# Optimization experiments

Measured on AMD Instinct MI355X. Metric: run time of the kernel, lower is better.

## Reference

```python
"""Interleaved hybrid diffusion backbone over latent tokens with an un-noised context prefix.

Inputs:
  x      (BATCH, SEQ, D_MODEL)     noisy latent tokens, flattened grid (row = t // GRID_W, col = t % GRID_W)
  c      (BATCH, D_MODEL)          per-sample conditioning vector (timestep + pooled condition)
  ctx    (BATCH, CTX_LEN, D_MODEL) context tokens (no grid, no position)
  c_ctx  (D_MODEL,)                learned constant modulation vector for context tokens
  plus per-layer weights (leading axis = layer or mixer-instance index).
Output:
  latent stream (BATCH, SEQ, D_MODEL) after DEPTH layers.

Layer i uses token mixer (i mod 3): 0 = differential attention, 1 = grouped 2-D Fourier mixing,
2 = multi-scale centred pooling; every layer then applies a squared-ReLU MLP. Each sub-layer is
sandwich-normalised (RMSNorm before and after) with adaLN shift/scale/gate.
"""
import math
import jax, jax.numpy as jnp
from jax import lax

D_MODEL = 2048
BATCH = 4
SEQ = 2048
DEPTH = 4

GRID_W = 64
CTX_LEN = 256
N_MIXERS = 3
N_HEADS = 16
HEAD_DIM = 64
V_HEAD_DIM = 2 * HEAD_DIM
ROPE_BASE = 10000.0
AXIS_ROT = HEAD_DIM // 2
Q_BLOCK = 128
SUBLN_EPS = 1e-5
N_FFT_GROUPS = 4
POOL_WINDOWS = (2, 4, 8, 16)
N_POOL_GROUPS = len(POOL_WINDOWS)
D_FF = 4 * D_MODEL
NORM_EPS = 1e-6
N_MOD = 6
N_A = len(range(0, DEPTH, N_MIXERS))
N_B = len(range(1, DEPTH, N_MIXERS))
N_C = len(range(2, DEPTH, N_MIXERS))


F32 = jnp.float32


def rmsnorm(x, g, eps=NORM_EPS):
    x32 = x.astype(F32)
    y = x32 * lax.rsqrt(jnp.mean(x32 * x32, axis=-1, keepdims=True) + eps)
    return y.astype(x.dtype) * g


def ada_mod(cond, w, b):
    m = jax.nn.silu(cond) @ w + b
    m = m.reshape(m.shape[:-1] + (N_MOD, 1, D_MODEL))
    return [m[..., k, :, :] for k in range(N_MOD)]


def axial_rope_tables(seq_len):
    rows = seq_len // GRID_W
    row = jnp.repeat(jnp.arange(rows), GRID_W).astype(F32)
    col = jnp.tile(jnp.arange(GRID_W), rows).astype(F32)
    n_freq = AXIS_ROT // 2
    inv = 1.0 / (ROPE_BASE ** (jnp.arange(n_freq, dtype=F32) / n_freq))
    ang = jnp.stack([row[:, None] * inv, col[:, None] * inv], axis=1)
    return jnp.cos(ang), jnp.sin(ang)


def apply_axial_rope(x, cos, sin):
    xs = x.reshape(x.shape[:-1] + (2, 2, AXIS_ROT // 2))
    a = xs[..., 0, :]
    b = xs[..., 1, :]
    cs = cos[None, :, None, None].astype(x.dtype)
    sn = sin[None, :, None, None].astype(x.dtype)
    out = jnp.stack([a * cs - b * sn, a * sn + b * cs], axis=-2)
    return out.reshape(x.shape)


def diff_attention(ul, uc, cos, sin, w_qkv, w_o, lq1, lk1, lq2, lk2, g_subln, lambda_init, with_ctx_out):
    B, L, _ = ul.shape

    def proj(u):
        q, k, v = jnp.split(u @ w_qkv, 3, axis=-1)
        sh = u.shape[:2]
        return (q.reshape(sh + (N_HEADS, 2, HEAD_DIM)),
                k.reshape(sh + (N_HEADS, 2, HEAD_DIM)),
                v.reshape(sh + (N_HEADS, V_HEAD_DIM)))

    ql, kl, vl = proj(ul)
    qc, kc, vc = proj(uc)
    ql = apply_axial_rope(ql, cos, sin)
    kl = apply_axial_rope(kl, cos, sin)
    lam = (jnp.exp(jnp.sum(lq1.astype(F32) * lk1.astype(F32)))
           - jnp.exp(jnp.sum(lq2.astype(F32) * lk2.astype(F32))) + lambda_init)
    scale = 1.0 / math.sqrt(HEAD_DIM)

    def attend(q, k, v):
        s = jnp.einsum('bqhcd,bkhcd->bhcqk', q, k).astype(F32) * scale
        p = jax.nn.softmax(s, axis=-1)
        a = (p[:, :, 0] - lam * p[:, :, 1]).astype(v.dtype)
        return jnp.einsum('bhqk,bkhe->bqhe', a, v)

    k_all = jnp.concatenate([kl, kc], axis=1)
    v_all = jnp.concatenate([vl, vc], axis=1)
    nb = L // Q_BLOCK
    qb = ql.reshape(B, nb, Q_BLOCK, N_HEADS, 2, HEAD_DIM).swapaxes(0, 1)
    ol = lax.map(lambda q: attend(q, k_all, v_all), qb)
    ol = ol.swapaxes(0, 1).reshape(B, L, N_HEADS, V_HEAD_DIM)

    def finish(o):
        o = rmsnorm(o, g_subln, SUBLN_EPS) * (1.0 - lambda_init)
        return o.reshape(o.shape[:2] + (N_HEADS * V_HEAD_DIM,)) @ w_o

    yl = finish(ol)
    yc = finish(attend(qc, kc, vc)) if with_ctx_out else None
    return yl, yc


def fourier_mix(u, w_out):
    B, L, D = u.shape
    ug = u.reshape(B, L, N_FFT_GROUPS, D // N_FFT_GROUPS).astype(F32)
    f = jnp.fft.fft2(ug, axes=(1, 3), norm='ortho').real
    return f.astype(u.dtype).reshape(B, L, D) @ w_out


def pool_mix(u, w_pool, pool_scale):
    L = u.shape[1]
    cg = D_MODEL // N_POOL_GROUPS
    t = jnp.arange(L)
    outs = []
    for g, w in enumerate(POOL_WINDOWS):
        ug = u[..., g * cg:(g + 1) * cg]
        cs = jnp.cumsum(ug.astype(F32), axis=1)
        cs = jnp.concatenate([jnp.zeros_like(cs[:, :1]), cs], axis=1)
        lo = jnp.clip(t - w // 2, 0, L)
        hi = jnp.clip(t - w // 2 + w, 0, L)
        cnt = (hi - lo).astype(F32)[None, :, None]
        mean = (jnp.take(cs, hi, axis=1) - jnp.take(cs, lo, axis=1)) / cnt
        outs.append((mean.astype(u.dtype) - ug) @ w_pool[g])
    return jnp.concatenate(outs, axis=-1) * pool_scale


def sq_relu_mlp(u, w1, w2):
    h = jax.nn.relu(u @ w1)
    return (h * h) @ w2


def setup_inputs(seed: int = 0) -> dict:
    key = jax.random.key(seed)
    ks = jax.random.split(key, 24)
    D = D_MODEL
    cg = D // N_POOL_GROUPS
    nrm = lambda k, shape, s: jax.random.normal(k, shape, F32) * s
    return {
        'x': nrm(ks[0], (BATCH, SEQ, D), 1.0),
        'c': nrm(ks[1], (BATCH, D), 1.0),
        'ctx': nrm(ks[2], (BATCH, CTX_LEN, D), 1.0),
        'c_ctx': nrm(ks[3], (D,), 1.0),
        'w_mod': nrm(ks[4], (DEPTH, D, N_MOD * D), 0.5 * D ** -0.5),
        'b_mod': nrm(ks[5], (DEPTH, N_MOD * D), 0.01),
        'g_mix_pre': 1.0 + nrm(ks[6], (DEPTH, D), 0.02),
        'g_mix_post': 1.0 + nrm(ks[7], (DEPTH, D), 0.02),
        'g_mlp_pre': 1.0 + nrm(ks[8], (DEPTH, D), 0.02),
        'g_mlp_post': 1.0 + nrm(ks[9], (DEPTH, D), 0.02),
        'w_qkv': nrm(ks[10], (N_A, D, 3 * D), D ** -0.5),
        'w_attn_out': nrm(ks[11], (N_A, N_HEADS * V_HEAD_DIM, D), (N_HEADS * V_HEAD_DIM) ** -0.5),
        'lambda_q1': nrm(ks[12], (N_A, HEAD_DIM), 0.1),
        'lambda_k1': nrm(ks[13], (N_A, HEAD_DIM), 0.1),
        'lambda_q2': nrm(ks[14], (N_A, HEAD_DIM), 0.1),
        'lambda_k2': nrm(ks[15], (N_A, HEAD_DIM), 0.1),
        'g_subln': 1.0 + nrm(ks[16], (N_A, V_HEAD_DIM), 0.02),
        'w_fourier_out': nrm(ks[17], (N_B, D, D), D ** -0.5),
        'w_pool': nrm(ks[18], (N_C, N_POOL_GROUPS, cg, cg), cg ** -0.5),
        'pool_scale': 1.0 + nrm(ks[19], (N_C, D), 0.1),
        'w_mlp_in': nrm(ks[20], (DEPTH, D, D_FF), D ** -0.5),
        'w_mlp_out': nrm(ks[21], (DEPTH, D_FF, D), D_FF ** -0.5),
    }


def reference(x, c, ctx, c_ctx, w_mod, b_mod, g_mix_pre, g_mix_post, g_mlp_pre, g_mlp_post,
              w_qkv, w_attn_out, lambda_q1, lambda_k1, lambda_q2, lambda_k2, g_subln,
              w_fourier_out, w_pool, pool_scale, w_mlp_in, w_mlp_out):
    xl, xc = x, ctx
    cos, sin = axial_rope_tables(xl.shape[1])
    ia = ib = ic = 0
    for i in range(DEPTH):
        last = i == DEPTH - 1
        kind = i % N_MIXERS
        need_ctx_in = (not last) or kind == 0
        sh1, sc1, gt1, sh2, sc2, gt2 = ada_mod(c, w_mod[i], b_mod[i])
        csh1, csc1, cgt1, csh2, csc2, cgt2 = ada_mod(c_ctx, w_mod[i], b_mod[i])

        ul = rmsnorm(xl, g_mix_pre[i]) * (1.0 + sc1) + sh1
        uc = rmsnorm(xc, g_mix_pre[i]) * (1.0 + csc1) + csh1 if need_ctx_in else None
        if kind == 0:
            lambda_init = 0.8 - 0.6 * math.exp(-0.3 * i)
            yl, yc = diff_attention(ul, uc, cos, sin, w_qkv[ia], w_attn_out[ia],
                                    lambda_q1[ia], lambda_k1[ia], lambda_q2[ia], lambda_k2[ia],
                                    g_subln[ia], lambda_init, not last)
            ia += 1
        elif kind == 1:
            yl = fourier_mix(ul, w_fourier_out[ib])
            yc = None if last else fourier_mix(uc, w_fourier_out[ib])
            ib += 1
        else:
            yl = pool_mix(ul, w_pool[ic], pool_scale[ic])
            yc = None if last else pool_mix(uc, w_pool[ic], pool_scale[ic])
            ic += 1
        xl = xl + gt1 * rmsnorm(yl, g_mix_post[i])

        vl = rmsnorm(xl, g_mlp_pre[i]) * (1.0 + sc2) + sh2
        xl = xl + gt2 * rmsnorm(sq_relu_mlp(vl, w_mlp_in[i], w_mlp_out[i]), g_mlp_post[i])

        if not last:
            xc = xc + cgt1 * rmsnorm(yc, g_mix_post[i])
            vc = rmsnorm(xc, g_mlp_pre[i]) * (1.0 + csc2) + csh2
            xc = xc + cgt2 * rmsnorm(sq_relu_mlp(vc, w_mlp_in[i], w_mlp_out[i]), g_mlp_post[i])
    return xl
```

## Files before the change

kernel.hip:

```cpp
#include <hip/hip_runtime.h>
#include <cstdio>
#include <cstdint>
#include <cmath>

#define PROBE_QKV 1
#define PROBE_FA 1
#define PROBE_FB 1
#define PROBE_MIX 1
#define PROBE_W1 1
#define PROBE_W2 1
#define PROBE_BAR 1
#define PROBE_ATT 1
#define PROBE_PRO 1
#define PROBE_THIN 1
#ifndef MK_MULTI
#define MK_MULTI 0
#endif

#define LAS __attribute__((address_space(3)))
#define GAS __attribute__((address_space(1)))
typedef unsigned short bf16_t;
typedef short bf16x8 __attribute__((ext_vector_type(8)));
typedef short s16x4 __attribute__((ext_vector_type(4)));
typedef float f32x4 __attribute__((ext_vector_type(4)));
// ... 424 lines not shown
        SB();
        {   s16x4 loA, hhA, loB, hhB, loC, hhC; float sum = 0.f;
            ATT_LDV(0, loA, hhA); ATT_LDV(1, loB, hhB); SB();
#define ATT_E(i, LOc, HHc, LOn, HHn) do { if ((i) + 2 < 16) ATT_LDV((i) + 2, LOn, HHn); SB(); \
            o[0][(i) & 3] = __builtin_amdgcn_mfma_f32_32x32x16_bf16(ATT_PA(pw0, (i) >> 2), ATT_VF(LOc, HHc), o[0][(i) & 3], 0, 0, 0); SB(); ATT_SMB(ta, tb, i, m1, sum, pw1); SB(); } while (0)
            ATT_E(0, loA, hhA, loC, hhC); ATT_E(1, loB, hhB, loA, hhA); ATT_E(2, loC, hhC, loB, hhB);
            ATT_E(3, loA, hhA, loC, hhC); ATT_E(4, loB, hhB, loA, hhA); ATT_E(5, loC, hhC, loB, hhB);
            ATT_E(6, loA, hhA, loC, hhC); ATT_E(7, loB, hhB, loA, hhA); ATT_E(8, loC, hhC, loB, hhB);
            ATT_E(9, loA, hhA, loC, hhC); ATT_E(10, loB, hhB, loA, hhA); ATT_E(11, loC, hhC, loB, hhB);
            ATT_E(12, loA, hhA, loC, hhC); ATT_E(13, loB, hhB, loA, hhA); ATT_E(14, loC, hhC, loB, hhB);
            ATT_E(15, loA, hhA, loC, hhC);
#undef ATT_E
            l1 += sum; }
#pragma unroll
        for (int ks = 0; ks < 4; ++ks) {
            s16x4 lo[4], hh[4];
#pragma unroll
            for (int d = 0; d < 4; ++d) ATT_LDV(4 * ks + d, lo[d], hh[d]);
#pragma unroll
            for (int d = 0; d < 4; ++d) o[1][d] = __builtin_amdgcn_mfma_f32_32x32x16_bf16(ATT_PA(pw1, ks), ATT_VF(lo[d], hh[d]), o[1][d], 0, 0, 0);
            SB();
        }
        asm volatile("s_waitcnt vmcnt(0)" ::: "memory");
        __syncthreads();
    }
#undef ATT_SMB
#undef ATT_SMA
#undef ATT_LDQK
#undef ATT_LDV
#undef ATT_VF
#undef ATT_PA
#undef SB
#undef ATT_GROW
#undef ATT_DMA
    l0 = half_sum(l0); l1 = half_sum(l1);
    const bool ok = SAFE || !__any(!(l0 > 7.9e-31f && l0 < 1.26e30f && l1 > 7.9e-31f && l1 < 1.26e30f));
    if (hi == 0) { wsf[r32] = 1.0f / l0; wsf[32 + r32] = P.lam / l1; }
    float ss[16];
#pragma unroll
    for (int r = 0; r < 16; ++r) ss[r] = 0.f;
#pragma unroll
    for (int g4 = 0; g4 < 4; ++g4) { const f32x4 a4 = *(const LAS f32x4*)(wsf + 8 * g4 + 4 * hi), b4 = *(const LAS f32x4*)(wsf + 32 + 8 * g4 + 4 * hi);
#pragma unroll
        for (int d = 0; d < 4; ++d)
#pragma unroll
            for (int e = 0; e < 4; ++e) { const float v = o[0][d][4 * g4 + e] * a4[e] - o[1][d][4 * g4 + e] * b4[e]; o[0][d][4 * g4 + e] = v; ss[4 * g4 + e] += v * v; } }
#pragma unroll
    for (int r = 0; r < 16; ++r) {
        float v = ss[r];
#pragma unroll
        for (int s = 1; s < 32; s <<= 1) v += __shfl_xor(v, s);
        ss[r] = (1.0f / sqrtf(v * (1.0f / 128.0f) + SUBLN_EPS)) * P.post;
    }
    bf16_t* Ow = P.O + (size_t)(q0 + wid * 32) * D + h * 128 + r32;
#pragma unroll
    for (int d = 0; d < 4; ++d) { const float gs = P.gsub[32 * d + r32];
#pragma unroll
        for (int r = 0; r < 16; ++r) { const int row = (r & 3) + 8 * (r >> 2) + 4 * hi; const float v = o[0][d][r] * ss[r] * gs;
            Ow[(size_t)row * D + 32 * d] = (bf16_t)(cvt_pk_bf16(v, 0.f) & 0xffffu); } }
    __syncthreads();
    return ok;
}
__device__ __forceinline__ void unit_checked(LAS unsigned char* lds, const Args& P, int b, int h, int q0, int nlat, int tid) {
    volatile LAS unsigned* flag = (volatile LAS unsigned*)(lds + MISC_OFF) + 16;
    const bool ok = unit<false>(lds, P, b, h, q0, nlat, tid);
    if (!ok && (tid & 63) == 0) *flag = 1u;
    __syncthreads();
    const unsigned f = *flag;
    __syncthreads();
    if (f) { if (tid == 0) *flag = 0u; (void)unit<true>(lds, P, b, h, q0, nlat, tid); }
}
}

struct ThinArgs {
    const float* xin_lat; const float* xin_ctx;
    const bf16_t* y;
    float* xout_lat; float* xout_ctx;
    const float* g_post; const float* gate;
    bf16_t* uout;
    const float* g_pre; const float* sc; const float* sh;
    const float* yc; int nslab;
    int nrows;
};
__device__ __forceinline__ void thin_phase(const ThinArgs& T, int gw, int ngw, int lane) {
#pragma unroll 1
    for (int row = gw; row < T.nrows; row += ngw) {
        const int mrow = row < ML ? (row >> 11) : 4;
        const float* xr = row < ML ? T.xin_lat + (size_t)row * D : T.xin_ctx + (size_t)(row - ML) * D;
        f32x4 xv[8];
#pragma unroll
        for (int j = 0; j < 8; ++j) xv[j] = *(const f32x4*)(xr + 256 * j + 4 * lane);
        if (T.y) {
            f32x4 yv[8]; float s = 0.f;
            if (row >= ML && T.nslab > 0) {
                const float* yr = T.yc + (size_t)(row - ML) * D;
#pragma unroll
                for (int j = 0; j < 8; ++j) yv[j] = *(const f32x4*)(yr + 256 * j + 4 * lane);
#pragma unroll 1
                for (int sl = 1; sl < T.nslab; ++sl) { yr += (size_t)MC * D;
#pragma unroll
                    for (int j = 0; j < 8; ++j) yv[j] = yv[j] + *(const f32x4*)(yr + 256 * j + 4 * lane); }
            } else {
                const bf16_t* yr = T.y + (size_t)row * D;
#pragma unroll
                for (int j = 0; j < 8; ++j) { const u32x2 v = *(const u32x2*)(yr + 256 * j + 4 * lane);
                    yv[j][0] = __uint_as_float(v.x << 16); yv[j][1] = __uint_as_float(v.x & 0xffff0000u); yv[j][2] = __uint_as_float(v.y << 16); yv[j][3] = __uint_as_float(v.y & 0xffff0000u); }
            }
#pragma unroll
            for (int j = 0; j < 8; ++j) s += (yv[j][0] * yv[j][0] + yv[j][1] * yv[j][1]) + (yv[j][2] * yv[j][2] + yv[j][3] * yv[j][3]);
            const float rs = 1.0f / sqrtf(wave_sum(s) * (1.0f / D) + NORM_EPS);
            const float* gt = T.gate + (size_t)mrow * MODROW;
#pragma unroll
            for (int j = 0; j < 8; ++j) { const f32x4 g = *(const f32x4*)(T.g_post + 256 * j + 4 * lane), a = *(const f32x4*)(gt + 256 * j + 4 * lane); xv[j] = xv[j] + a * ((yv[j] * rs) * g); }
            float* xo = row < ML ? (T.xout_lat ? T.xout_lat + (size_t)row * D : nullptr) : (T.xout_ctx ? T.xout_ctx + (size_t)(row - ML) * D : nullptr);
            if (xo) {
#pragma unroll
                for (int j = 0; j < 8; ++j) *(f32x4*)(xo + 256 * j + 4 * lane) = xv[j]; }
        }
        if (T.uout) {
            float s = 0.f;
#pragma unroll
            for (int j = 0; j < 8; ++j) s += (xv[j][0] * xv[j][0] + xv[j][1] * xv[j][1]) + (xv[j][2] * xv[j][2] + xv[j][3] * xv[j][3]);
            const float rs = 1.0f / sqrtf(wave_sum(s) * (1.0f / D) + NORM_EPS);
            const float* scp = T.sc + (size_t)mrow * MODROW; const float* shp = T.sh + (size_t)mrow * MODROW;
            bf16_t* uo = T.uout + (size_t)row * D;
#pragma unroll
            for (int j = 0; j < 8; ++j) { const f32x4 g = *(const f32x4*)(T.g_pre + 256 * j + 4 * lane), a = *(const f32x4*)(scp + 256 * j + 4 * lane), c = *(const f32x4*)(shp + 256 * j + 4 * lane);
                const f32x4 u = ((xv[j] * rs) * g) * (a + 1.0f) + c;
                u32x2 w; w.x = cvt_pk_bf16(u[0], u[1]); w.y = cvt_pk_bf16(u[2], u[3]); *(u32x2*)(uo + 256 * j + 4 * lane) = w; }
        }
    }
}
__device__ __forceinline__ void pool_phase(const bf16_t* U, bf16_t* Dm, int nrows, int gw, int ngw, int lane) {
    for (int row = gw; row < nrows; row += ngw) {
        int base, t, Ls;
        if (row < ML) { base = row & ~2047; t = row & 2047; Ls = SEQ; } else { const int i = row - ML; base = ML + (i & ~255); t = i & 255; Ls = CL; }
#pragma unroll
        for (int j = 0; j < 8; ++j) {
            const int w = 2 << (j >> 1); int lo = t - (w >> 1), hi = lo + w; lo = lo < 0 ? 0 : lo; hi = hi > Ls ? Ls : hi;
            const bf16_t* p = U + (size_t)base * D + 256 * j + 4 * lane;
            f32x4 s = {0.f, 0.f, 0.f, 0.f};
            for (int tt = lo; tt < hi; ++tt) { const u32x2 v = *(const u32x2*)(p + (size_t)tt * D);
                s[0] += __uint_as_float(v.x << 16); s[1] += __uint_as_float(v.x & 0xffff0000u); s[2] += __uint_as_float(v.y << 16); s[3] += __uint_as_float(v.y & 0xffff0000u); }
            const u32x2 cv = *(const u32x2*)(p + (size_t)t * D);
            const float inv = 1.0f / (float)(hi - lo);
            f32x4 d; d[0] = s[0] * inv - __uint_as_float(cv.x << 16); d[1] = s[1] * inv - __uint_as_float(cv.x & 0xffff0000u); d[2] = s[2] * inv - __uint_as_float(cv.y << 16); d[3] = s[3] * inv - __uint_as_float(cv.y & 0xffff0000u);
            u32x2 o; o.x = cvt_pk_bf16(d[0], d[1]); o.y = cvt_pk_bf16(d[2], d[3]);
            *(u32x2*)(Dm + (size_t)row * D + 256 * j + 4 * lane) = o;
        }
    }
}

struct TrDesc { const float* src; bf16_t* dst; int N, K; int perm; };
__device__ __forceinline__ void tr_load(const TrDesc& d, f32x4 (&v)[16], int lane) {
    const int kq = lane >> 4, n4 = lane & 15;
#pragma unroll
    for (int i = 0; i < 16; ++i) v[i] = __builtin_nontemporal_load((const f32x4*)(d.src + (size_t)(4 * i + kq) * d.N + 4 * n4));
}
__device__ __forceinline__ void tr_store(const TrDesc& d, const f32x4 (&v)[16], LAS float* scr, int lane) {
    const int kq = lane >> 4, n4 = lane & 15;
#pragma unroll
    for (int i = 0; i < 16; ++i) { LAS float* s = scr + (4 * i + kq) * 65 + 4 * n4; s[0] = v[i][0]; s[1] = v[i][1]; s[2] = v[i][2]; s[3] = v[i][3]; }
    asm volatile("s_waitcnt lgkmcnt(0)" ::: "memory");
    const int c = lane & 7;
#pragma unroll
    for (int j = 0; j < 8; ++j) { const int n = (lane >> 3) + 8 * j; int sc = n;
        if (d.perm) { const int jj = n >> 1, which = n & 1, ax = jj >> 4, f = jj & 15; sc = ax * 32 + which * 16 + f; }
        const LAS float* s = scr + (8 * c) * 65 + sc;
        u32x4 o; o.x = cvt_pk_bf16(s[0 * 65], s[1 * 65]); o.y = cvt_pk_bf16(s[2 * 65], s[3 * 65]); o.z = cvt_pk_bf16(s[4 * 65], s[5 * 65]); o.w = cvt_pk_bf16(s[6 * 65], s[7 * 65]);
        *(u32x4*)(d.dst + (size_t)n * d.K + 8 * c) = o; }
    asm volatile("s_waitcnt lgkmcnt(0)" ::: "memory");
}

struct Params {
    const float* in[22];
    float* out; unsigned char* ws;
    float lam_init0, lam_init3;
    int ph_lo, ph_hi;
};

template <int PART>
__device__ __forceinline__ void prologue(const Params& P, LAS unsigned char* lds, int tid, int wave, int lane, int vcu, int G) {
    unsigned char* ws = P.ws;
    const float* c_in = P.in[1]; const float* cctx = P.in[3]; const float* w_mod = P.in[4]; const float* b_mod = P.in[5];
    LAS float* sil = (LAS float*)lds;
    LAS float* red = (LAS float*)(lds + 65536);
    for (int i = tid; i < 5 * D; i += NTHR) { const int r = i / D, k = i % D; const float x = r < 4 ? c_in[r * D + k] : cctx[k]; sil[k * 8 + r] = x / (1.0f + __expf(-x)); }
    __syncthreads();
    float* mod = (float*)(ws + WS_MOD);
    for (int item = (PART == 1 ? 192 : 0) + blockIdx.x; item < (PART == 0 ? 192 : 4 * 192); item += G) {
        const int l = item / 192, col = (item % 192) * 64 + lane;
        const float* W = w_mod + (size_t)l * D * MODROW + col;
        float a0 = 0.f, a1 = 0.f, a2 = 0.f, a3 = 0.f, a4 = 0.f;
        const int k0 = wave * 256;
        for (int kk = 0; kk < 256; kk += 32) {
            float w[32];
#pragma unroll
            for (int j = 0; j < 32; ++j) w[j] = __builtin_nontemporal_load(W + (size_t)(k0 + kk + j) * MODROW);
#pragma unroll
            for (int j = 0; j < 32; ++j) { const f32x4 s4 = *(const LAS f32x4*)(sil + (k0 + kk + j) * 8); const float s5 = sil[(k0 + kk + j) * 8 + 4];
                a0 += s4[0] * w[j]; a1 += s4[1] * w[j]; a2 += s4[2] * w[j]; a3 += s4[3] * w[j]; a4 += s5 * w[j]; }
        }
        red[(wave * 5 + 0) * 64 + lane] = a0; red[(wave * 5 + 1) * 64 + lane] = a1; red[(wave * 5 + 2) * 64 + lane] = a2; red[(wave * 5 + 3) * 64 + lane] = a3; red[(wave * 5 + 4) * 64 + lane] = a4;
        __syncthreads();
        if (wave < 5) { float s = b_mod[l * MODROW + col];
#pragma unroll
            for (int w8 = 0; w8 < 8; ++w8) s += red[(w8 * 5 + wave) * 64 + lane];
            mod[((size_t)l * 5 + wave) * MODROW + col] = s; }
        __syncthreads();
    }
    LAS float* scr = (LAS float*)(lds + wave * 16640);
    const int gw = vcu * NWAVES + wave, NGW = G * NWAVES;
    bf16_t* Wqkv = (bf16_t*)(ws + WS_WQKV); bf16_t* Wo = (bf16_t*)(ws + WS_WO); bf16_t* Wf = (bf16_t*)(ws + WS_WF); bf16_t* Wp = (bf16_t*)(ws + WS_WPOOL);
    bf16_t* W1 = (bf16_t*)(ws + WS_W1); bf16_t* W2 = (bf16_t*)(ws + WS_W2);
// ... 38 lines not shown
                u32x4 o; o.x = cvt_pk_bf16(vals[0], vals[1]); o.y = cvt_pk_bf16(vals[2], vals[3]); o.z = cvt_pk_bf16(vals[4], vals[5]); o.w = cvt_pk_bf16(vals[6], vals[7]); *(u32x4*)dst = o; continue; }
            r -= C_T1;
            if (r < C_A2) { row = r / 512; col0 = (r % 512) * 8; dst = A2 + (size_t)row * 4096 + col0; N = 2048; scale = 0.022097086912079608f; }
            else { r -= C_A2; row = r / 64; col0 = (r % 64) * 8; dst = A2C + (size_t)row * 512 + col0; N = 256; scale = 0.0625f; }
            (void)ncol; (void)negsin;
            { const int cs = col0 / N, n0 = col0 % N; float vals[8];
#pragma unroll
              for (int e = 0; e < 8; ++e) { const int idx = (row * (n0 + e)) & (N - 1); const float a = (float)idx * (2.0f / (float)N); vals[e] = (cs ? -sinpif(a) : cospif(a)) * scale; }
              u32x4 o; o.x = cvt_pk_bf16(vals[0], vals[1]); o.y = cvt_pk_bf16(vals[2], vals[3]); o.z = cvt_pk_bf16(vals[4], vals[5]); o.w = cvt_pk_bf16(vals[6], vals[7]); *(u32x4*)dst = o; }
        }
    }
}

struct Ctx { LAS unsigned char* lds; int tid, lane, wave, G, bx, vcu, gw, NGW; };
#if MK_MULTI
#define GRID_BAR() do { } while (0)
#else
#define GRID_BAR() xcd_barrier(bar)
#endif
#define PH_BEGIN(k) if ((k) >= P.ph_lo && (k) < P.ph_hi) {
#define PH_END(k)   if ((k) + 1 < P.ph_hi) { GRID_BAR(); for (int rb_ = 1; rb_ < PROBE_BAR; ++rb_) GRID_BAR(); } }
#define WSP(T, off) ((T*)(P.ws + (off)))

template <int L, int PH0>
__device__ __forceinline__ void layer(const Params& P, const Ctx& C, const XcdBarrier& bar) {
    constexpr int kind = L % 3; constexpr bool lastl = (L == 3);
    constexpr int Mact = lastl ? ML : MT;
    constexpr int NMIX = (kind == 2) ? 1 : 2;
    LAS unsigned char* lds = C.lds;
    if constexpr (kind == 0) {
        constexpr int ia = L / 3;
        PH_BEGIN(PH0)
        { pg8::Sched S{}; S.A = (const char*)WSP(bf16_t, WS_U); S.B = (const char*)(WSP(bf16_t, WS_WQKV) + (size_t)ia * 3 * D * D); S.lda = D * 2; S.ldb = D * 2; S.nt = D / 64;
          S.nM = MT / 256; S.nN = 3 * D / 256; S.ngroups = 1; S.a_g = 0; S.b_g = 0; S.G = C.G; S.c = C.bx;
          pg8::EpiQKV E{WSP(bf16_t, WS_Q), WSP(const float, WS_ROPE)};
          _Pragma("unroll") for (int rep_ = 0; rep_ < PROBE_QKV; ++rep_) { int tid_ = C.tid; if (rep_) { __builtin_amdgcn_sched_barrier(0); __syncthreads(); asm volatile("" : "+v"(tid_)); __builtin_amdgcn_sched_barrier(0); } pg8::gemm_phase(lds, S, E, tid_); } }
        PH_END(PH0)
        PH_BEGIN(PH0 + 1)
        { const float* lq1 = P.in[12] + ia * 64; const float* lk1 = P.in[13] + ia * 64; const float* lq2 = P.in[14] + ia * 64; const float* lk2 = P.in[15] + ia * 64;
          const float d1 = wave_sum(lq1[C.lane] * lk1[C.lane]), d2 = wave_sum(lq2[C.lane] * lk2[C.lane]);
          const float li = (L == 0) ? P.lam_init0 : P.lam_init3;
          att::Args A{WSP(bf16_t, WS_Q), WSP(bf16_t, WS_K), WSP(bf16_t, WS_V), WSP(bf16_t, WS_O), P.in[16] + ia * 128, expf(d1) - expf(d2) + li, 1.0f - li};
          _Pragma("unroll 1") for (int rep_ = 0; rep_ < PROBE_ATT; ++rep_) {
          constexpr int nlat_units = NB * NH * (SEQ / 256);
          const int per = (nlat_units + C.G - 1) / C.G;
#pragma unroll 1
          for (int i = 0; i < per; ++i) {
              if constexpr (false) { if (i == (C.vcu & 1)) { int tid_ = C.tid; asm volatile("" : "+v"(tid_));
                  prologue<1>(P, lds, tid_, __builtin_amdgcn_readfirstlane(tid_ >> 6), tid_ & 63, C.vcu, C.G); __syncthreads(); } }
              const int uu = C.vcu * per + i; if (uu < nlat_units) { const int bh = uu >> 3, qb = uu & 7; { int tid_ = C.tid; asm volatile("" : "+v"(tid_)); att::unit_checked(lds, A, bh >> 4, bh & 15, (bh >> 4) * SEQ + qb * 256, SEQ / 64, tid_); } } }
          if constexpr (!lastl) { for (int uc = C.bx; uc < NB * NH; uc += C.G) { const int b = uc >> 4, h = uc & 15; { int tid_ = C.tid; asm volatile("" : "+v"(tid_)); att::unit_checked(lds, A, b, h, ML + b * CL, 0, tid_); } } } } }
        PH_END(PH0 + 1)
    } else if constexpr (kind == 1) {
        PH_BEGIN(PH0)
        { pg8::Sched S{}; S.A = (const char*)WSP(bf16_t, WS_T1); S.B = (const char*)WSP(bf16_t, WS_U); S.lda = 512 * 2; S.ldb = D * 2; S.nt = 8; S.nM = 4; S.nN = Mact / 256; S.ngroups = 4; S.a_g = 0; S.b_g = 512 * 2; S.G = C.G; S.c = C.bx;
          pg8::EpiFA E{WSP(bf16_t, WS_YT), WSP(bf16_t, WS_YTC)};
          _Pragma("unroll") for (int rep_ = 0; rep_ < PROBE_FA; ++rep_) { int tid_ = C.tid; if (rep_) { __builtin_amdgcn_sched_barrier(0); __syncthreads(); asm volatile("" : "+v"(tid_)); __builtin_amdgcn_sched_barrier(0); } pg8::gemm_phase(lds, S, E, tid_); } }
        PH_END(PH0)
        PH_BEGIN(PH0 + 1)
        { pg8::Sched S{}; S.A = (const char*)WSP(bf16_t, WS_A2); S.B = (const char*)WSP(bf16_t, WS_YT); S.lda = 4096 * 2; S.ldb = 16384 * 2; S.nt = 64; S.nM = 8; S.nN = 8; S.ngroups = 4; S.a_g = 0; S.b_g = 4096 * 2; S.G = C.G; S.c = C.bx;
          pg8::EpiBf16<0> E{WSP(bf16_t, WS_O), (unsigned)D, SEQ};
          _Pragma("unroll") for (int rep_ = 0; rep_ < PROBE_FB; ++rep_) { int tid_ = C.tid; if (rep_) { __builtin_amdgcn_sched_barrier(0); __syncthreads(); asm volatile("" : "+v"(tid_)); __builtin_amdgcn_sched_barrier(0); } pg8::gemm_phase(lds, S, E, tid_); }
          if constexpr (!lastl) { pg8::Sched S2{}; S2.A = (const char*)WSP(bf16_t, WS_A2C); S2.B = (const char*)WSP(bf16_t, WS_YTC); S2.lda = 512 * 2; S2.ldb = 2048 * 2; S2.nt = 8; S2.nM = 1; S2.nN = 8; S2.ngroups = 4; S2.a_g = 0; S2.b_g = 512 * 2; S2.G = C.G; S2.c = C.bx;
            pg8::EpiBf16<0> E2{WSP(bf16_t, WS_O) + (size_t)ML * D, (unsigned)D, CL};
            _Pragma("unroll") for (int rep_ = 0; rep_ < PROBE_FB; ++rep_) { int tid_ = C.tid; if (rep_) { __builtin_amdgcn_sched_barrier(0); __syncthreads(); asm volatile("" : "+v"(tid_)); __builtin_amdgcn_sched_barrier(0); } pg8::gemm_phase(lds, S2, E2, tid_); } } }
        PH_END(PH0 + 1)
    } else {
        PH_BEGIN(PH0) for (int rep_ = 0; rep_ < PROBE_THIN; ++rep_) pool_phase(WSP(bf16_t, WS_U), WSP(bf16_t, WS_O), Mact, C.gw, C.NGW, C.lane); PH_END(PH0)
    }
    PH_BEGIN(PH0 + NMIX)
    { pg8::Sched S{}; S.A = (const char*)WSP(bf16_t, WS_O); S.lda = D * 2; S.G = C.G; S.c = C.bx;
      if constexpr (kind == 2) { S.B = (const char*)WSP(bf16_t, WS_WPOOL); S.ldb = 512 * 2; S.nt = 8; S.nM = Mact / 256; S.nN = 2; S.ngroups = 4; S.a_g = 512 * 2; S.b_g = 512 * 512 * 2;
          pg8::EpiY E{WSP(bf16_t, WS_Y), (unsigned)D, P.in[19], 512}; _Pragma("unroll") for (int rep_ = 0; rep_ < PROBE_MIX; ++rep_) { int tid_ = C.tid; if (rep_) { __builtin_amdgcn_sched_barrier(0); __syncthreads(); asm volatile("" : "+v"(tid_)); __builtin_amdgcn_sched_barrier(0); } pg8::gemm_phase(lds, S, E, tid_); } }
      else { S.B = kind == 0 ? (const char*)(WSP(bf16_t, WS_WO) + (size_t)(L / 3) * D * D) : (const char*)WSP(bf16_t, WS_WF); S.ldb = D * 2; S.nt = D / 64; S.nM = ML / 256; S.nN = D / 256; S.ngroups = 1;
          pg8::EpiY E{WSP(bf16_t, WS_Y), (unsigned)D, nullptr, 0}; _Pragma("unroll") for (int rep_ = 0; rep_ < PROBE_MIX; ++rep_) { int tid_ = C.tid; if (rep_) { __builtin_amdgcn_sched_barrier(0); __syncthreads(); asm volatile("" : "+v"(tid_)); __builtin_amdgcn_sched_barrier(0); } pg8::gemm_phase(lds, S, E, tid_); }
          if constexpr (!lastl) { pg8::Sched S2 = S; S2.A = (const char*)(WSP(bf16_t, WS_O) + (size_t)ML * D); S2.nt = D / 64 / NSPLIT; S2.nM = MC / 256; S2.ngroups = NSPLIT; S2.a_g = (D / NSPLIT) * 2; S2.b_g = (D / NSPLIT) * 2;
              pg8::EpiF32 E2{WSP(float, WS_YC), (unsigned)D, nullptr, 0, (size_t)MC * D}; _Pragma("unroll") for (int rep_ = 0; rep_ < PROBE_MIX; ++rep_) { int tid_ = C.tid; if (rep_) { __builtin_amdgcn_sched_barrier(0); __syncthreads(); asm volatile("" : "+v"(tid_)); __builtin_amdgcn_sched_barrier(0); } pg8::gemm_phase(lds, S2, E2, tid_); } } } }
    PH_END(PH0 + NMIX)
    PH_BEGIN(PH0 + NMIX + 1)
    { const float* modl = WSP(const float, WS_MOD) + (size_t)L * 5 * MODROW; float* X = WSP(float, WS_X);
      ThinArgs T{}; T.xin_lat = L == 0 ? P.in[0] : X; T.xin_ctx = L == 0 ? P.in[2] : X + (size_t)ML * D; T.y = WSP(const bf16_t, WS_Y); T.xout_lat = X; T.xout_ctx = X + (size_t)ML * D;
      T.yc = WSP(const float, WS_YC); T.nslab = (kind == 2 || lastl) ? 0 : NSPLIT;
      T.g_post = P.in[7] + L * D; T.gate = modl + 2 * D; T.uout = WSP(bf16_t, WS_U); T.g_pre = P.in[8] + L * D; T.sc = modl + 4 * D; T.sh = modl + 3 * D; T.nrows = Mact;
      thin_phase(T, C.gw, C.NGW, C.lane);
      for (int rep_ = 1; rep_ < PROBE_THIN; ++rep_) { ThinArgs T2 = T; if (T2.xout_lat) { T2.xout_lat = WSP(float, WS_END); T2.xout_ctx = WSP(float, WS_END) + (size_t)ML * D; } if (T2.uout) T2.uout = WSP(bf16_t, WS_END + 80 * MiB); thin_phase(T2, C.gw, C.NGW, C.lane); } }
    PH_END(PH0 + NMIX + 1)
    PH_BEGIN(PH0 + NMIX + 2)
    { pg8::Sched S{}; S.A = (const char*)WSP(bf16_t, WS_U); S.B = (const char*)(WSP(bf16_t, WS_W1) + (size_t)L * FF * D); S.lda = D * 2; S.ldb = D * 2; S.nt = D / 64; S.nM = Mact / 256; S.nN = FF / 256; S.ngroups = 1; S.G = C.G; S.c = C.bx;
      pg8::EpiBf16<1> E{WSP(bf16_t, WS_H), (unsigned)FF, 0}; _Pragma("unroll") for (int rep_ = 0; rep_ < PROBE_W1; ++rep_) { int tid_ = C.tid; if (rep_) { __builtin_amdgcn_sched_barrier(0); __syncthreads(); asm volatile("" : "+v"(tid_)); __builtin_amdgcn_sched_barrier(0); } pg8::gemm_phase(lds, S, E, tid_); } }
    PH_END(PH0 + NMIX + 2)
    PH_BEGIN(PH0 + NMIX + 3)
    { pg8::Sched S{}; S.A = (const char*)WSP(bf16_t, WS_H); S.B = (const char*)(WSP(bf16_t, WS_W2) + (size_t)L * D * FF); S.lda = FF * 2; S.ldb = FF * 2; S.nt = FF / 64; S.nM = ML / 256; S.nN = D / 256; S.ngroups = 1; S.G = C.G; S.c = C.bx;
      pg8::EpiY E{WSP(bf16_t, WS_Y), (unsigned)D, nullptr, 0}; _Pragma("unroll") for (int rep_ = 0; rep_ < PROBE_W2; ++rep_) { int tid_ = C.tid; if (rep_) { __builtin_amdgcn_sched_barrier(0); __syncthreads(); asm volatile("" : "+v"(tid_)); __builtin_amdgcn_sched_barrier(0); } pg8::gemm_phase(lds, S, E, tid_); }
      if constexpr (!lastl) { pg8::Sched S2 = S; S2.A = (const char*)(WSP(bf16_t, WS_H) + (size_t)ML * FF); S2.nt = FF / 64 / NSPLIT; S2.nM = MC / 256; S2.ngroups = NSPLIT; S2.a_g = (FF / NSPLIT) * 2; S2.b_g = (FF / NSPLIT) * 2;
          pg8::EpiF32 E2{WSP(float, WS_YC), (unsigned)D, nullptr, 0, (size_t)MC * D}; _Pragma("unroll") for (int rep_ = 0; rep_ < PROBE_W2; ++rep_) { int tid_ = C.tid; if (rep_) { __builtin_amdgcn_sched_barrier(0); __syncthreads(); asm volatile("" : "+v"(tid_)); __builtin_amdgcn_sched_barrier(0); } pg8::gemm_phase(lds, S2, E2, tid_); } } }
    PH_END(PH0 + NMIX + 3)
    PH_BEGIN(PH0 + NMIX + 4)
    { const float* modl = WSP(const float, WS_MOD) + (size_t)L * 5 * MODROW; float* X = WSP(float, WS_X);
      ThinArgs T{}; T.xin_lat = X; T.xin_ctx = X + (size_t)ML * D; T.y = WSP(const bf16_t, WS_Y); T.xout_lat = lastl ? P.out : X; T.xout_ctx = X + (size_t)ML * D;
      T.yc = WSP(const float, WS_YC); T.nslab = lastl ? 0 : NSPLIT;
      T.g_post = P.in[9] + L * D; T.gate = modl + 5 * D; T.nrows = Mact;
      if constexpr (!lastl) { const float* modn = modl + 5 * MODROW; T.uout = WSP(bf16_t, WS_U); T.g_pre = P.in[6] + (L + 1) * D; T.sc = modn + 1 * D; T.sh = modn + 0 * D; }
      thin_phase(T, C.gw, C.NGW, C.lane);
      for (int rep_ = 1; rep_ < PROBE_THIN; ++rep_) { ThinArgs T2 = T; if (T2.xout_lat) { T2.xout_lat = WSP(float, WS_END); T2.xout_ctx = WSP(float, WS_END) + (size_t)ML * D; } if (T2.uout) T2.uout = WSP(bf16_t, WS_END + 80 * MiB); thin_phase(T2, C.gw, C.NGW, C.lane); } }
    PH_END(PH0 + NMIX + 4)
}
constexpr int PH_L0 = 2, PH_L1 = PH_L0 + 7, PH_L2 = PH_L1 + 7, PH_L3 = PH_L2 + 6, N_PHASES = PH_L3 + 7;

__global__ void __launch_bounds__(NTHR, 2) fwd_kernel(Params P) {
    extern __shared__ __attribute__((aligned(16))) unsigned char lds_raw[];
    Ctx C; C.lds = (LAS unsigned char*)lds_raw;
    C.tid = threadIdx.x; C.lane = C.tid & 63; C.wave = __builtin_amdgcn_readfirstlane(C.tid >> 6);
    C.G = gridDim.x; C.bx = blockIdx.x; C.vcu = (C.G % 8 == 0) ? (C.bx % 8) * (C.G / 8) + C.bx / 8 : C.bx;
    C.gw = C.vcu * NWAVES + C.wave; C.NGW = C.G * NWAVES;
    for (int u = C.tid; u < (LDS_BYTES - LDSCTL_OFF) / 4; u += NTHR) ((LAS unsigned*)(C.lds + LDSCTL_OFF))[u] = 0u;
    __syncthreads();
#if MK_MULTI
    XcdBarrier bar{};
#else
    XcdBarrier bar = xcd_barrier_post(WSP(unsigned, WS_CTL) + CW_BAR, (volatile LAS unsigned*)(C.lds + MISC_OFF) + 8);
#endif
    PH_BEGIN(0) for (int rep_ = 0; rep_ < PROBE_PRO; ++rep_) { prologue<2>(P, C.lds, C.tid, C.wave, C.lane, C.vcu, C.G); __syncthreads(); } PH_END(0)
#if !MK_MULTI
    if (P.ph_lo == 0 && P.ph_hi > 1) {
        volatile LAS unsigned* st = (volatile LAS unsigned*)(C.lds + MISC_OFF) + 8;
        if (C.tid == 0) { unsigned* bw = WSP(unsigned, WS_CTL) + CW_BAR; bool okc = (C.G % 8 == 0);
            for (unsigned j = 0; j < 16; ++j) { const unsigned cnt = xb_ld(&bw[XB_XCNT(j)]); okc = okc && (cnt == (j < 8 ? (unsigned)C.G / 8u : 0u)); }
            st[3] = okc ? st[2] * 8u + bar.x : (unsigned)blockIdx.x; }
        __syncthreads();
        C.bx = (int)st[3]; C.vcu = (C.G % 8 == 0) ? (C.bx % 8) * (C.G / 8) + C.bx / 8 : C.bx; C.gw = C.vcu * NWAVES + C.wave;
    }
#endif
    PH_BEGIN(1)
    { const float* mod = WSP(const float, WS_MOD);
      ThinArgs T{}; T.xin_lat = P.in[0]; T.xin_ctx = P.in[2]; T.y = nullptr; T.uout = WSP(bf16_t, WS_U); T.g_pre = P.in[6]; T.sc = mod + 1 * D; T.sh = mod + 0 * D; T.nrows = MT;
      thin_phase(T, C.gw, C.NGW, C.lane);
      for (int rep_ = 1; rep_ < PROBE_THIN; ++rep_) { ThinArgs T2 = T; if (T2.xout_lat) { T2.xout_lat = WSP(float, WS_END); T2.xout_ctx = WSP(float, WS_END) + (size_t)ML * D; } if (T2.uout) T2.uout = WSP(bf16_t, WS_END + 80 * MiB); thin_phase(T2, C.gw, C.NGW, C.lane); } }
    PH_END(1)
    layer<0, PH_L0>(P, C, bar);
    layer<1, PH_L1>(P, C, bar);
    layer<2, PH_L2>(P, C, bar);
    layer<3, PH_L3>(P, C, bar);
}
#undef PH_BEGIN
#undef PH_END
#undef GRID_BAR

extern "C" void kernel_launch(void* const* d_in, const int* in_sizes, int n_in, void* d_out, int out_size, void* d_ws, size_t ws_size, hipStream_t stream) {
    static int grid = 0;
    if (grid == 0) {
        if (n_in != 22 || out_size != ML * D || ws_size < WS_END + 128 * MiB) { fprintf(stderr, "kernel_launch: unexpected problem: n_in %d out %d ws %zu (need %zu)\n", n_in, out_size, ws_size, (size_t)WS_END); grid = -1; return; }
        int dev = 0, cus = 0, per_cu = 0;
        if (hipGetDevice(&dev) != hipSuccess || hipDeviceGetAttribute(&cus, hipDeviceAttributeMultiprocessorCount, dev) != hipSuccess) { grid = -1; return; }
        if (hipFuncSetAttribute((const void*)fwd_kernel, hipFuncAttributeMaxDynamicSharedMemorySize, LDS_BYTES) != hipSuccess) { fprintf(stderr, "kernel_launch: hipFuncSetAttribute failed\n"); grid = -1; return; }
        if (hipOccupancyMaxActiveBlocksPerMultiprocessor(&per_cu, (const void*)fwd_kernel, NTHR, LDS_BYTES) != hipSuccess || per_cu < 1) fprintf(stderr, "kernel_launch: occupancy query says %d\n", per_cu);
        (void)hipGetLastError();
        grid = cus;
    }
    if (grid < 0) return;
    (void)in_sizes;
    hipMemsetAsync((char*)d_ws + WS_CTL, 0, CTL_BYTES, stream);
    Params p{};
    for (int i = 0; i < 22; ++i) p.in[i] = (const float*)d_in[i];
    p.out = (float*)d_out; p.ws = (unsigned char*)d_ws;
    p.lam_init0 = (float)(0.8 - 0.6 * exp(-0.3 * 0.0)); p.lam_init3 = (float)(0.8 - 0.6 * exp(-0.3 * 3.0));
#if MK_MULTI
    for (int ph = 0; ph < N_PHASES; ++ph) { p.ph_lo = ph; p.ph_hi = ph + 1; hipLaunchKernelGGL(fwd_kernel, dim3(grid), dim3(NTHR), LDS_BYTES, stream, p); }
#else
    p.ph_lo = 0; p.ph_hi = N_PHASES;
    hipLaunchKernelGGL(fwd_kernel, dim3(grid), dim3(NTHR), LDS_BYTES, stream, p);
#endif
    const hipError_t le = hipPeekAtLastError();
    if (le != hipSuccess) fprintf(stderr, "kernel_launch: launch failed: %s\n", hipGetErrorName(le));
}
```

Measured before the change: 4.136 ms.

## Stage per-sample norm/mod vectors in LDS and prefetch rows in thin phase

Restructures the fused residual/RMSNorm/adaLN thin phase to iterate per sample group, precombining gate*g_post and g_pre*(1+scale) into LDS once per group instead of reloading three or four global vectors per row. It also double-buffers the next group's first row loads in registers to hide latency, and maps rows to blocks by block index rather than the virtual-CU wave order. This adds block barriers per group and more register pressure from the two buffers.

```diff
diff --git a/kernel.hip b/kernel.hip
--- a/kernel.hip
+++ b/kernel.hip
@@ -530,54 +530,70 @@
     const float* yc; int nslab;
     int nrows;
 };
-__device__ __forceinline__ void thin_phase(const ThinArgs& T, int gw, int ngw, int lane) {
+__device__ __forceinline__ void thin_phase(const ThinArgs& T, LAS unsigned char* lds, int bx, int G, int tid, int wave, int lane) {
+    LAS float* ta = (LAS float*)lds; LAS float* tg = ta + D; LAS float* ts = tg + D;
+    const int ngroups = T.nrows > ML ? 5 : 4;
+    f32x4 xvb[2][8]; u32x2 yrb[2][8];
+#define THIN_LOAD(gq, lr, XV, YR) do { const int row_ = ((gq) < 4 ? (gq) * SEQ : ML) + (lr); const float* xr_ = (gq) < 4 ? T.xin_lat + (size_t)row_ * D : T.xin_ctx + (size_t)(row_ - ML) * D; \
+        _Pragma("unroll") for (int j = 0; j < 8; ++j) XV[j] = *(const f32x4*)(xr_ + 256 * j + 4 * lane); \
+        if (T.y && !((gq) == 4 && T.nslab > 0)) { const bf16_t* yr_ = T.y + (size_t)row_ * D; _Pragma("unroll") for (int j = 0; j < 8; ++j) YR[j] = *(const u32x2*)(yr_ + 256 * j + 4 * lane); } } while (0)
+    const int lrow0 = wave + 8 * bx;
+    if (lrow0 < SEQ) THIN_LOAD(0, lrow0, xvb[0], yrb[0]);
+#pragma unroll
+    for (int gb = 0; gb < 5; ++gb) if (gb < ngroups) {
+        f32x4 (&xv)[8] = xvb[gb & 1]; u32x2 (&yraw)[8] = yrb[gb & 1];
+        const int gsize = gb < 4 ? SEQ : MC, gbase = gb < 4 ? gb * SEQ : ML;
+        const bool slabs = (gb == 4) && T.nslab > 0;
+        if (gb + 1 < ngroups && lrow0 < (gb + 1 < 4 ? SEQ : MC)) THIN_LOAD(gb + 1, lrow0, xvb[(gb + 1) & 1], yrb[(gb + 1) & 1]);
+        {   const int c4 = 4 * tid;
+            if (T.y) { const f32x4 g = *(const f32x4*)(T.g_post + c4), a = *(const f32x4*)(T.gate + (size_t)gb * MODROW + c4); *(LAS f32x4*)(ta + c4) = a * g; }
+            if (T.uout) { const f32x4 g = *(const f32x4*)(T.g_pre + c4), s = *(const f32x4*)(T.sc + (size_t)gb * MODROW + c4), h = *(const f32x4*)(T.sh + (size_t)gb * MODROW + c4);
+                *(LAS f32x4*)(tg + c4) = g * (s + 1.0f); *(LAS f32x4*)(ts + c4) = h; } }
+        __syncthreads();
 #pragma unroll 1
-    for (int row = gw; row < T.nrows; row += ngw) {
-        const int mrow = row < ML ? (row >> 11) : 4;
-        const float* xr = row < ML ? T.xin_lat + (size_t)row * D : T.xin_ctx + (size_t)(row - ML) * D;
-        f32x4 xv[8];
-#pragma unroll
-        for (int j = 0; j < 8; ++j) xv[j] = *(const f32x4*)(xr + 256 * j + 4 * lane);
-        if (T.y) {
-            f32x4 yv[8]; float s = 0.f;
-            if (row >= ML && T.nslab > 0) {
-                const float* yr = T.yc + (size_t)(row - ML) * D;
-#pragma unroll
-                for (int j = 0; j < 8; ++j) yv[j] = *(const f32x4*)(yr + 256 * j + 4 * lane);
+        for (int lrow = lrow0; lrow < gsize; lrow += 8 * G) {
+            const int row = gbase + lrow;
+            if (lrow != lrow0) THIN_LOAD(gb, lrow, xv, yraw);
+            if (T.y) {
+                f32x4 yv[8]; float s = 0.f;
+                if (slabs) {
+                    const float* yr = T.yc + (size_t)(row - ML) * D;
+#pragma unroll
+                    for (int j = 0; j < 8; ++j) yv[j] = *(const f32x4*)(yr + 256 * j + 4 * lane);
 #pragma unroll 1
-                for (int sl = 1; sl < T.nslab; ++sl) { yr += (size_t)MC * D;
-#pragma unroll
-                    for (int j = 0; j < 8; ++j) yv[j] = yv[j] + *(const f32x4*)(yr + 256 * j + 4 * lane); }
-            } else {
-                const bf16_t* yr = T.y + (size_t)row * D;
-#pragma unroll
-                for (int j = 0; j < 8; ++j) { const u32x2 v = *(const u32x2*)(yr + 256 * j + 4 * lane);
-                    yv[j][0] = __uint_as_float(v.x << 16); yv[j][1] = __uint_as_float(v.x & 0xffff0000u); yv[j][2] = __uint_as_float(v.y << 16); yv[j][3] = __uint_as_float(v.y & 0xffff0000u); }
+                    for (int sl = 1; sl < T.nslab; ++sl) { yr += (size_t)MC * D;
+#pragma unroll
+                        for (int j = 0; j < 8; ++j) yv[j] = yv[j] + *(const f32x4*)(yr + 256 * j + 4 * lane); }
+                } else {
+#pragma unroll
+                    for (int j = 0; j < 8; ++j) { const u32x2 v = yraw[j];
+                        yv[j][0] = __uint_as_float(v.x << 16); yv[j][1] = __uint_as_float(v.x & 0xffff0000u); yv[j][2] = __uint_as_float(v.y << 16); yv[j][3] = __uint_as_float(v.y & 0xffff0000u); }
+                }
+#pragma unroll
+                for (int j = 0; j < 8; ++j) s += (yv[j][0] * yv[j][0] + yv[j][1] * yv[j][1]) + (yv[j][2] * yv[j][2] + yv[j][3] * yv[j][3]);
+                const float rs = 1.0f / sqrtf(wave_sum(s) * (1.0f / D) + NORM_EPS);
+#pragma unroll
+                for (int j = 0; j < 8; ++j) { const f32x4 a = *(const LAS f32x4*)(ta + 256 * j + 4 * lane); xv[j] = xv[j] + a * (yv[j] * rs); }
+                float* xo = gb < 4 ? (T.xout_lat ? T.xout_lat + (size_t)row * D : nullptr) : (T.xout_ctx ? T.xout_ctx + (size_t)(row - ML) * D : nullptr);
+                if (xo) {
+#pragma unroll
+                    for (int j = 0; j < 8; ++j) *(f32x4*)(xo + 256 * j + 4 * lane) = xv[j]; }
             }
-#pragma unroll
-            for (int j = 0; j < 8; ++j) s += (yv[j][0] * yv[j][0] + yv[j][1] * yv[j][1]) + (yv[j][2] * yv[j][2] + yv[j][3] * yv[j][3]);
-            const float rs = 1.0f / sqrtf(wave_sum(s) * (1.0f / D) + NORM_EPS);
-            const float* gt = T.gate + (size_t)mrow * MODROW;
-#pragma unroll
-            for (int j = 0; j < 8; ++j) { const f32x4 g = *(const f32x4*)(T.g_post + 256 * j + 4 * lane), a = *(const f32x4*)(gt + 256 * j + 4 * lane); xv[j] = xv[j] + a * ((yv[j] * rs) * g); }
-            float* xo = row < ML ? (T.xout_lat ? T.xout_lat + (size_t)row * D : nullptr) : (T.xout_ctx ? T.xout_ctx + (size_t)(row - ML) * D : nullptr);
-            if (xo) {
-#pragma unroll
-                for (int j = 0; j < 8; ++j) *(f32x4*)(xo + 256 * j + 4 * lane) = xv[j]; }
+            if (T.uout) {
+                float s = 0.f;
+#pragma unroll
+                for (int j = 0; j < 8; ++j) s += (xv[j][0] * xv[j][0] + xv[j][1] * xv[j][1]) + (xv[j][2] * xv[j][2] + xv[j][3] * xv[j][3]);
+                const float rs = 1.0f / sqrtf(wave_sum(s) * (1.0f / D) + NORM_EPS);
+                bf16_t* uo = T.uout + (size_t)row * D;
+#pragma unroll
+                for (int j = 0; j < 8; ++j) { const f32x4 g = *(const LAS f32x4*)(tg + 256 * j + 4 * lane), c = *(const LAS f32x4*)(ts + 256 * j + 4 * lane);
+                    const f32x4 u = (xv[j] * rs) * g + c;
+                    u32x2 w; w.x = cvt_pk_bf16(u[0], u[1]); w.y = cvt_pk_bf16(u[2], u[3]); *(u32x2*)(uo + 256 * j + 4 * lane) = w; }
+            }
         }
-        if (T.uout) {
-            float s = 0.f;
-#pragma unroll
-            for (int j = 0; j < 8; ++j) s += (xv[j][0] * xv[j][0] + xv[j][1] * xv[j][1]) + (xv[j][2] * xv[j][2] + xv[j][3] * xv[j][3]);
-            const float rs = 1.0f / sqrtf(wave_sum(s) * (1.0f / D) + NORM_EPS);
-            const float* scp = T.sc + (size_t)mrow * MODROW; const float* shp = T.sh + (size_t)mrow * MODROW;
-            bf16_t* uo = T.uout + (size_t)row * D;
-#pragma unroll
-            for (int j = 0; j < 8; ++j) { const f32x4 g = *(const f32x4*)(T.g_pre + 256 * j + 4 * lane), a = *(const f32x4*)(scp + 256 * j + 4 * lane), c = *(const f32x4*)(shp + 256 * j + 4 * lane);
-                const f32x4 u = ((xv[j] * rs) * g) * (a + 1.0f) + c;
-                u32x2 w; w.x = cvt_pk_bf16(u[0], u[1]); w.y = cvt_pk_bf16(u[2], u[3]); *(u32x2*)(uo + 256 * j + 4 * lane) = w; }
-        }
-    }
+        __syncthreads();
+    }
+#undef THIN_LOAD
 }
 __device__ __forceinline__ void pool_phase(const bf16_t* U, bf16_t* Dm, int nrows, int gw, int ngw, int lane) {
     for (int row = gw; row < nrows; row += ngw) {
@@ -782,8 +798,8 @@
       ThinArgs T{}; T.xin_lat = L == 0 ? P.in[0] : X; T.xin_ctx = L == 0 ? P.in[2] : X + (size_t)ML * D; T.y = WSP(const bf16_t, WS_Y); T.xout_lat = X; T.xout_ctx = X + (size_t)ML * D;
       T.yc = WSP(const float, WS_YC); T.nslab = (kind == 2 || lastl) ? 0 : NSPLIT;
       T.g_post = P.in[7] + L * D; T.gate = modl + 2 * D; T.uout = WSP(bf16_t, WS_U); T.g_pre = P.in[8] + L * D; T.sc = modl + 4 * D; T.sh = modl + 3 * D; T.nrows = Mact;
-      thin_phase(T, C.gw, C.NGW, C.lane);
-      for (int rep_ = 1; rep_ < PROBE_THIN; ++rep_) { ThinArgs T2 = T; if (T2.xout_lat) { T2.xout_lat = WSP(float, WS_END); T2.xout_ctx = WSP(float, WS_END) + (size_t)ML * D; } if (T2.uout) T2.uout = WSP(bf16_t, WS_END + 80 * MiB); thin_phase(T2, C.gw, C.NGW, C.lane); } }
+      thin_phase(T, C.lds, C.bx, C.G, C.tid, C.wave, C.lane);
+      for (int rep_ = 1; rep_ < PROBE_THIN; ++rep_) { ThinArgs T2 = T; if (T2.xout_lat) { T2.xout_lat = WSP(float, WS_END); T2.xout_ctx = WSP(float, WS_END) + (size_t)ML * D; } if (T2.uout) T2.uout = WSP(bf16_t, WS_END + 80 * MiB); thin_phase(T2, C.lds, C.bx, C.G, C.tid, C.wave, C.lane); } }
     PH_END(PH0 + NMIX + 1)
     PH_BEGIN(PH0 + NMIX + 2)
     { pg8::Sched S{}; S.A = (const char*)WSP(bf16_t, WS_U); S.B = (const char*)(WSP(bf16_t, WS_W1) + (size_t)L * FF * D); S.lda = D * 2; S.ldb = D * 2; S.nt = D / 64; S.nM = Mact / 256; S.nN = FF / 256; S.ngroups = 1; S.G = C.G; S.c = C.bx;
@@ -801,8 +817,8 @@
       T.yc = WSP(const float, WS_YC); T.nslab = lastl ? 0 : NSPLIT;
       T.g_post = P.in[9] + L * D; T.gate = modl + 5 * D; T.nrows = Mact;
       if constexpr (!lastl) { const float* modn = modl + 5 * MODROW; T.uout = WSP(bf16_t, WS_U); T.g_pre = P.in[6] + (L + 1) * D; T.sc = modn + 1 * D; T.sh = modn + 0 * D; }
-      thin_phase(T, C.gw, C.NGW, C.lane);
-      for (int rep_ = 1; rep_ < PROBE_THIN; ++rep_) { ThinArgs T2 = T; if (T2.xout_lat) { T2.xout_lat = WSP(float, WS_END); T2.xout_ctx = WSP(float, WS_END) + (size_t)ML * D; } if (T2.uout) T2.uout = WSP(bf16_t, WS_END + 80 * MiB); thin_phase(T2, C.gw, C.NGW, C.lane); } }
+      thin_phase(T, C.lds, C.bx, C.G, C.tid, C.wave, C.lane);
+      for (int rep_ = 1; rep_ < PROBE_THIN; ++rep_) { ThinArgs T2 = T; if (T2.xout_lat) { T2.xout_lat = WSP(float, WS_END); T2.xout_ctx = WSP(float, WS_END) + (size_t)ML * D; } if (T2.uout) T2.uout = WSP(bf16_t, WS_END + 80 * MiB); thin_phase(T2, C.lds, C.bx, C.G, C.tid, C.wave, C.lane); } }
     PH_END(PH0 + NMIX + 4)
 }
 constexpr int PH_L0 = 2, PH_L1 = PH_L0 + 7, PH_L2 = PH_L1 + 7, PH_L3 = PH_L2 + 6, N_PHASES = PH_L3 + 7;
@@ -834,8 +850,8 @@
     PH_BEGIN(1)
     { const float* mod = WSP(const float, WS_MOD);
       ThinArgs T{}; T.xin_lat = P.in[0]; T.xin_ctx = P.in[2]; T.y = nullptr; T.uout = WSP(bf16_t, WS_U); T.g_pre = P.in[6]; T.sc = mod + 1 * D; T.sh = mod + 0 * D; T.nrows = MT;
-      thin_phase(T, C.gw, C.NGW, C.lane);
-      for (int rep_ = 1; rep_ < PROBE_THIN; ++rep_) { ThinArgs T2 = T; if (T2.xout_lat) { T2.xout_lat = WSP(float, WS_END); T2.xout_ctx = WSP(float, WS_END) + (size_t)ML * D; } if (T2.uout) T2.uout = WSP(bf16_t, WS_END + 80 * MiB); thin_phase(T2, C.gw, C.NGW, C.lane); } }
+      thin_phase(T, C.lds, C.bx, C.G, C.tid, C.wave, C.lane);
+      for (int rep_ = 1; rep_ < PROBE_THIN; ++rep_) { ThinArgs T2 = T; if (T2.xout_lat) { T2.xout_lat = WSP(float, WS_END); T2.xout_ctx = WSP(float, WS_END) + (size_t)ML * D; } if (T2.uout) T2.uout = WSP(bf16_t, WS_END + 80 * MiB); thin_phase(T2, C.lds, C.bx, C.G, C.tid, C.wave, C.lane); } }
     PH_END(1)
     layer<0, PH_L0>(P, C, bar);
     layer<1, PH_L1>(P, C, bar);
```

New measurement: 4.122 ms (median of 2 runs). About the same (-0.3%).
